# Kernel tuning notes

Measured on AMD Instinct MI355X. Metric: run time of the kernel, lower is better.

Reference implementation:

```python
"""Hybrid streaming-encoder residual block (DEPTH layers, post-norm DeepNorm).

Each layer:
  mixer sublayer : one combined input projection of the residual stream x, partitioned into
                   (a) Conformer convolution branch (GLU -> causal depthwise conv w31 -> LayerNorm -> swish -> pointwise),
                   (b) DSA-style sparse attention branch (lightweight ReLU indexer selects top-k chunk-causal keys,
                       which are gathered and attended with rotary softmax attention),
                   (c) per-channel sigmoid gate logits, one D_MODEL-wide gate per branch.
                   Branches are projected to D_MODEL, gated, summed, and passed through one output projection.
                   x <- LayerNorm(alpha * x + mixer(x))
  channel mixer  : squared-ReLU MLP, x <- LayerNorm(alpha * x + mlp(x))
Input  x: (BATCH, SEQ, D_MODEL) float32; per-layer parameters stacked on a leading DEPTH axis.
Output  : (BATCH, SEQ, D_MODEL).
"""
import jax, jax.numpy as jnp
from jax import lax
import numpy as np

D_MODEL = 1024
BATCH = 8
SEQ = 4096
DEPTH = 1

CHUNK = 64
Q_BLOCK = 64
D_CONV = D_MODEL // 2
CONV_WIDTH = 31
N_HEADS = 8
HEAD_DIM = 64
D_ATTN = N_HEADS * HEAD_DIM
N_IDX_HEADS = 8
IDX_DIM = 64
TOPK_MAX = 256
D_FF = 4 * D_MODEL
N_BRANCHES = 2
ROPE_THETA = 10000.0
LN_EPS = 1e-5
NEG_INF = -1e30
DEEPNORM_ALPHA = (2.0 * DEPTH) ** 0.25
DEEPNORM_BETA = (8.0 * DEPTH) ** -0.25
IN_SPLIT_SIZES = (D_CONV, D_CONV, D_ATTN, D_ATTN, D_ATTN,
                  N_IDX_HEADS * IDX_DIM, IDX_DIM, N_IDX_HEADS, D_MODEL, D_MODEL)
D_IN = sum(IN_SPLIT_SIZES)


def layer_norm(x, g, b):
    xf = x.astype(jnp.float32)
    mu = jnp.mean(xf, axis=-1, keepdims=True)
    var = jnp.mean(jnp.square(xf - mu), axis=-1, keepdims=True)
    return ((xf - mu) * lax.rsqrt(var + LN_EPS) * g.astype(jnp.float32)
            + b.astype(jnp.float32)).astype(x.dtype)


def rope(x, pos):
    """Rotary embedding over the full last dim. x: [B, T, H, d], pos: [T]."""
    d = x.shape[-1]
    inv_freq = ROPE_THETA ** (-jnp.arange(0, d, 2, dtype=jnp.float32) / d)
    ang = pos.astype(jnp.float32)[:, None] * inv_freq[None, :]
    cos = jnp.cos(ang)[:, None, :]
    sin = jnp.sin(ang)[:, None, :]
    xf = x.astype(jnp.float32)
    x1, x2 = xf[..., : d // 2], xf[..., d // 2:]
    return jnp.concatenate([x1 * cos - x2 * sin, x2 * cos + x1 * sin], axis=-1).astype(x.dtype)


def conformer_conv_branch(a, b, dw_w, dw_b, ln_g, ln_b, w_out):
    """a, b: [B, T, D_CONV] GLU halves from the combined projection."""
    u = a * jax.nn.sigmoid(b)
    u = lax.conv_general_dilated(
        u, dw_w[:, None, :].astype(u.dtype), window_strides=(1,),
        padding=[(CONV_WIDTH - 1, 0)],
        dimension_numbers=('NWC', 'WIO', 'NWC'),
        feature_group_count=D_CONV) + dw_b
    u = jax.nn.silu(layer_norm(u, ln_g, ln_b))
    return u @ w_out


def dsa_sparse_attention(q, k, v, qi, ki, wi, pos):
    """q,k,v: [B,L,H,hd] (rotary applied to q,k); qi: [B,L,HI,dI]; ki: [B,L,dI]; wi: [B,L,HI].
    Returns [B, L, H*hd]."""
    B, L = q.shape[0], q.shape[1]
    dt = q.dtype
    topk = min(TOPK_MAX, L // 4)
    n_blk = L // Q_BLOCK
    key_chunk = pos // CHUNK
    ki_f = ki.astype(jnp.float32)
    kv = jnp.concatenate([k, v], axis=-1)

    def to_blocks(t):
        return t.reshape(B, n_blk, Q_BLOCK, *t.shape[2:]).swapaxes(0, 1)

    def attend_block(args):
        qb, qib, wb, start = args
        q_chunk = (start + jnp.arange(Q_BLOCK)) // CHUNK
        admissible = key_chunk[None, :] <= q_chunk[:, None]
        logits = jnp.einsum('bqhd,bsd->bqhs', qib.astype(jnp.float32), ki_f) * (IDX_DIM ** -0.5)
        iscore = jnp.einsum('bqhs,bqh->bqs', jax.nn.relu(logits), wb.astype(jnp.float32))
        iscore = jnp.where(admissible[None], iscore, NEG_INF)
        _, idx = lax.top_k(iscore, topk)
        valid = (idx // CHUNK) <= q_chunk[None, :, None]
        kv_sel = jax.vmap(lambda kvb, ib: kvb[ib])(kv, idx)
        k_sel, v_sel = jnp.split(kv_sel, 2, axis=-1)
        s = jnp.einsum('bqhd,bqkhd->bhqk', qb.astype(jnp.float32),
                       k_sel.astype(jnp.float32)) * (HEAD_DIM ** -0.5)
        s = jnp.where(valid[:, None], s, NEG_INF)
        p = jax.nn.softmax(s, axis=-1).astype(dt)
        return jnp.einsum('bhqk,bqkhd->bqhd', p, v_sel)

    starts = jnp.arange(n_blk, dtype=jnp.int32) * Q_BLOCK
    o = lax.map(attend_block, (to_blocks(q), to_blocks(qi), to_blocks(wi), starts))
    return o.swapaxes(0, 1).reshape(B, L, N_HEADS * HEAD_DIM)


def setup_inputs(seed: int = 0) -> dict:
    key = jax.random.key(seed)
    ks = jax.random.split(key, 20)
    f32 = jnp.float32

    def nrm(k, shape, scale):
        return jax.random.normal(k, shape, f32) * scale

    def gain(k, n):
        return 1.0 + 0.05 * jax.random.normal(k, (DEPTH, n), f32)

    return {
        "x": jax.random.normal(ks[0], (BATCH, SEQ, D_MODEL), f32),
        "w_in": nrm(ks[1], (DEPTH, D_MODEL, D_IN), D_MODEL ** -0.5),
        "dw_w": nrm(ks[2], (DEPTH, CONV_WIDTH, D_CONV), CONV_WIDTH ** -0.5),
        "dw_b": nrm(ks[3], (DEPTH, D_CONV), 0.02),
        "conv_ln_g": gain(ks[4], D_CONV),
        "conv_ln_b": nrm(ks[5], (DEPTH, D_CONV), 0.02),
        "w_conv_out": nrm(ks[6], (DEPTH, D_CONV, D_MODEL), D_CONV ** -0.5),
        "idx_k_ln_g": gain(ks[7], IDX_DIM),
        "idx_k_ln_b": nrm(ks[8], (DEPTH, IDX_DIM), 0.02),
        "w_attn_out": nrm(ks[9], (DEPTH, D_ATTN, D_MODEL), D_ATTN ** -0.5),
        "gate_b": nrm(ks[10], (DEPTH, N_BRANCHES, D_MODEL), 0.02),
        "w_out": nrm(ks[11], (DEPTH, D_MODEL, D_MODEL), DEEPNORM_BETA * D_MODEL ** -0.5),
        "ln1_g": gain(ks[12], D_MODEL),
        "ln1_b": nrm(ks[13], (DEPTH, D_MODEL), 0.02),
        "w_ff_in": nrm(ks[14], (DEPTH, D_MODEL, D_FF), D_MODEL ** -0.5),
        "w_ff_out": nrm(ks[15], (DEPTH, D_FF, D_MODEL), DEEPNORM_BETA * D_FF ** -0.5),
        "ln2_g": gain(ks[16], D_MODEL),
        "ln2_b": nrm(ks[17], (DEPTH, D_MODEL), 0.02),
    }


def reference(x, w_in, dw_w, dw_b, conv_ln_g, conv_ln_b, w_conv_out, idx_k_ln_g, idx_k_ln_b,
              w_attn_out, gate_b, w_out, ln1_g, ln1_b, w_ff_in, w_ff_out, ln2_g, ln2_b):
    B, L, _ = x.shape
    pos = jnp.arange(L, dtype=jnp.int32)
    split_points = np.cumsum(np.array(IN_SPLIT_SIZES))[:-1].tolist()
    for layer in range(DEPTH):
        proj = x @ w_in[layer]
        (conv_a, conv_b, q, k, v, qi, ki, wi, g_conv, g_attn) = jnp.split(proj, split_points, axis=-1)

        conv_out = conformer_conv_branch(conv_a, conv_b, dw_w[layer], dw_b[layer],
                                         conv_ln_g[layer], conv_ln_b[layer], w_conv_out[layer])

        q = rope(q.reshape(B, L, N_HEADS, HEAD_DIM), pos)
        k = rope(k.reshape(B, L, N_HEADS, HEAD_DIM), pos)
        v = v.reshape(B, L, N_HEADS, HEAD_DIM)
        qi = rope(qi.reshape(B, L, N_IDX_HEADS, IDX_DIM), pos)
        ki = rope(layer_norm(ki, idx_k_ln_g[layer], idx_k_ln_b[layer])[:, :, None, :], pos)[:, :, 0, :]
        wi = wi * (N_IDX_HEADS ** -0.5)
        attn = dsa_sparse_attention(q, k, v, qi, ki, wi, pos)
        attn_out = attn @ w_attn_out[layer]

        merged = (jax.nn.sigmoid(g_conv + gate_b[layer, 0]) * conv_out
                  + jax.nn.sigmoid(g_attn + gate_b[layer, 1]) * attn_out)
        mixer = merged @ w_out[layer]
        x = layer_norm(DEEPNORM_ALPHA * x + mixer, ln1_g[layer], ln1_b[layer])

        h = jnp.square(jax.nn.relu(x @ w_ff_in[layer]))
        x = layer_norm(DEEPNORM_ALPHA * x + h @ w_ff_out[layer], ln2_g[layer], ln2_b[layer])
    return x
```

## Files before the change

### kernel.hip

```cpp
#include <hip/hip_runtime.h>
#include <hip/hip_cooperative_groups.h>
#include <cstdio>
#include <cstdint>
namespace cg = cooperative_groups;
namespace pg8 {
#define PG8_LAS __attribute__((address_space(3)))
typedef unsigned short bf16_t;
typedef short bf16x8 __attribute__((ext_vector_type(8)));
typedef float f32x4 __attribute__((ext_vector_type(4)));
typedef unsigned u32x4 __attribute__((ext_vector_type(4)));
constexpr int BM = 256, BK = 64, HALF = 128, HTB = HALF * BK * 2  , STAGE_BYTES = 8 * HTB, NXCD = 8, WGM = 8;

__host__ __device__ __forceinline__ int lds_byte(int r, int c) { const int st = (r >> 4) * 2 + (c >> 5), rr = r & 15, cc = c & 31, ob = rr * 64 + cc * 2; return st * 1024 + (ob ^ (((ob >> 9) & 1) << 5)); }
__host__ __device__ __forceinline__ void stage_rc(int b, int& R, int& C) { const int st = b / 1024, sb = b % 1024, swz = sb ^ (((sb >> 9) & 1) << 5); R = (st >> 1) * 16 + swz / 64; C = (st & 1) * 32 + (swz % 64) / 2; }
__host__ __device__ __forceinline__ int perm32(int rho) { const int n = rho >> 4, i = rho & 15; return 8 * (i >> 2) + 4 * n + (i & 3); }

struct Unit { int pm, pn; };
struct Gemm { const bf16_t* A; const bf16_t* Bt; int M, N, K; };

struct StaticOrder {
    int nM, nN, nwg, G, c;
    __host__ __device__ void init(int M, int N, int G_, int c_) { nM = M / BM; nN = N / BM; nwg = nM * nN; G = G_; c = c_; }
    __host__ __device__ bool next(int i, Unit& u) const {
        const long L = (long)i * G + c; if (L >= nwg) return false;
// ... 74 lines not shown
        const int row0 = u.pm * BM + wr * 64 + fr; const int col0 = u.pn * BM + wc * 32 + 4 * fq;
#pragma unroll
        for (int ai = 0; ai < 2; ++ai)
#pragma unroll
            for (int m = 0; m < 4; ++m) { const size_t row = (size_t)(row0 + ai * HALF + m * 16);
#pragma unroll
                for (int bj = 0; bj < 2; ++bj)
#pragma unroll
                    for (int n = 0; n < 2; ++n) { const int col = col0 + bj * HALF + n * 16;
                        const f32x4 b = *(const f32x4*)(base + row * 1024 + col); const f32x4 a = acc[ai][bj][m][n];
                        *(f32x4*)(out + row * 1024 + col) = b * alpha + a; } }
    }
};

template <class Epi, class Sched, bool ALIGN_EPI = false, bool SP2 = false>
__device__ __forceinline__ void gemm_phase(PG8_LAS unsigned char* lds, const Gemm g, const Sched& S, const Epi& E) {
    const int tid = threadIdx.x, wid = __builtin_amdgcn_readfirstlane(tid >> 6), lane = tid & 63, wr = wid >> 2, wc = wid & 3, fr = lane & 15, fq = lane >> 4;
    const int K = g.K, nt = K / BK;
    unsigned voffA[2], voffB[2];
#pragma unroll
    for (int i = 0; i < 2; ++i) { int R, C; stage_rc(tid * 16 + i * 8192, R, C); const int Rb = Epi::PERM ? ((R & ~31) + perm32(R & 31)) : R;
        voffA[i] = (unsigned)(R * K + C) * 2u; voffB[i] = (unsigned)(Rb * K + C) * 2u; }
    const size_t kstep = (size_t)(BK * 2);
    const size_t hstep = (size_t)HALF * K * 2;
    const size_t tstep = 2 * hstep;
    const unsigned ldsw = (unsigned)wid * 1024u;
    const int aoff = lds_byte(wr * 64 + fr, fq * 8), boff = lds_byte(wc * 32 + fr, fq * 8);
#define PG8_SA(b, h) (((b) * 2 + (h)) * HTB)
#define PG8_SB(b, h) ((4 + (b) * 2 + (h)) * HTB)
#define PG8_STAGE(bufoff, gbase, voff) do { _Pragma("unroll") for (int _i = 0; _i < 2; ++_i) \
        __builtin_amdgcn_global_load_lds((const unsigned*)((const char*)(gbase) + (voff)[_i]), (PG8_LAS unsigned*)(lds + (bufoff) + ldsw + _i * 8192), 16, 0, 0); } while (0)
#define PG8_LDA(dst, b, h) do { _Pragma("unroll") for (int m = 0; m < 4; ++m) _Pragma("unroll") for (int k = 0; k < 2; ++k) dst[m][k] = *(const PG8_LAS bf16x8*)(lds + PG8_SA(b, h) + aoff + m * 2048 + k * 1024); } while (0)
#define PG8_LDB(dst, b, h) do { _Pragma("unroll") for (int n = 0; n < 2; ++n) _Pragma("unroll") for (int k = 0; k < 2; ++k) dst[n][k] = *(const PG8_LAS bf16x8*)(lds + PG8_SB(b, h) + boff + n * 2048 + k * 1024); } while (0)
#define PG8_MMA(ai, bj, At, Bt) do { __builtin_amdgcn_s_setprio(1); _Pragma("unroll") for (int m = 0; m < 4; ++m) _Pragma("unroll") for (int n = 0; n < 2; ++n) _Pragma("unroll") for (int k = 0; k < 2; ++k) \
        acc[ai][bj][m][n] = __builtin_amdgcn_mfma_f32_16x16x32_bf16(Bt[n][k], At[m][k], acc[ai][bj][m][n], 0, 0, 0); __builtin_amdgcn_s_setprio(0); } while (0)
#define PG8_WAIT_V(n) asm volatile("s_waitcnt vmcnt(" #n ")" ::: "memory")
#define PG8_WAIT_L(n) asm volatile("s_waitcnt lgkmcnt(" #n ")" ::: "memory")
#define PG8_BAR __builtin_amdgcn_s_barrier()
#define PG8_SCHED __builtin_amdgcn_sched_barrier(0)
    Unit cur, nxt; int ui = 0;
    if (!S.next(0, cur)) return;
    f32x4 acc[2][2][4][2];
#pragma unroll
    for (int a = 0; a < 2; ++a)
#pragma unroll
        for (int b = 0; b < 2; ++b)
#pragma unroll
            for (int m = 0; m < 4; ++m)
#pragma unroll
                for (int n = 0; n < 2; ++n) acc[a][b][m][n] = (f32x4){0.f, 0.f, 0.f, 0.f};
    bf16x8 At[4][2], B0[2][2], B1[2][2];
    const char* cA = (const char*)g.A + (size_t)cur.pm * tstep; const char* cB = (const char*)g.Bt + (size_t)cur.pn * tstep;
    S.a_ready(cur);
    if constexpr (SP2) {
        PG8_STAGE(PG8_SB(0, 0), cB, voffB); PG8_STAGE(PG8_SB(0, 1), cB + hstep, voffB); PG8_STAGE(PG8_SA(0, 0), cA, voffA); PG8_STAGE(PG8_SA(0, 1), cA + hstep, voffA);
        if (wr == 1) PG8_BAR;
        PG8_WAIT_V(2); PG8_BAR;
        PG8_STAGE(PG8_SB(1, 0), cB + kstep, voffB); PG8_STAGE(PG8_SA(1, 0), cA + kstep, voffA); PG8_STAGE(PG8_SB(1, 1), cB + hstep + kstep, voffB);
        PG8_WAIT_V(6); PG8_BAR;
    } else {
        PG8_STAGE(PG8_SB(0, 0), cB, voffB); PG8_STAGE(PG8_SA(0, 0), cA, voffA); PG8_STAGE(PG8_SB(0, 1), cB + hstep, voffB); PG8_STAGE(PG8_SA(0, 1), cA + hstep, voffA);
        if (wr == 1) PG8_BAR;
        PG8_WAIT_V(4); PG8_BAR;
        PG8_STAGE(PG8_SB(1, 0), cB + kstep, voffB); PG8_STAGE(PG8_SA(1, 0), cA + kstep, voffA); PG8_STAGE(PG8_SB(1, 1), cB + hstep + kstep, voffB);
        PG8_WAIT_V(6); PG8_BAR;
    }
    for (;;) {
        const bool has_next = S.next(ui + 1, nxt);
        const char* nA = has_next ? (const char*)g.A + (size_t)nxt.pm * tstep : cA; const char* nB = has_next ? (const char*)g.Bt + (size_t)nxt.pn * tstep : cB;
        for (int t = 0; t < nt; t += 2) {
            const bool last = (t == nt - 2);
            const char* a1 = cA + (size_t)(t + 1) * kstep;
            const char* a2 = last ? nA : cA + (size_t)(t + 2) * kstep; const char* b2 = last ? nB : cB + (size_t)(t + 2) * kstep;
            const char* a3 = a2 + kstep; const char* b3 = b2 + kstep;
            if (last && has_next) S.a_ready(nxt);
            if constexpr (SP2) {
            PG8_LDB(B0, 0, 0); PG8_LDB(B1, 0, 1); PG8_SCHED; PG8_LDA(At, 0, 0); PG8_STAGE(PG8_SA(1, 1), a1 + hstep, voffA);
            PG8_WAIT_V(8); PG8_WAIT_L(0); PG8_BAR; PG8_MMA(0, 0, At, B0); PG8_MMA(0, 1, At, B1); PG8_BAR; PG8_SCHED;
            PG8_LDA(At, 0, 1); PG8_STAGE(PG8_SB(0, 0), b2, voffB); PG8_STAGE(PG8_SB(0, 1), b2 + hstep, voffB); PG8_STAGE(PG8_SA(0, 0), a2, voffA);
            PG8_WAIT_V(8); PG8_WAIT_L(0); PG8_BAR; PG8_MMA(1, 0, At, B0); PG8_MMA(1, 1, At, B1); PG8_BAR; PG8_SCHED;
            PG8_LDB(B0, 1, 0); PG8_LDB(B1, 1, 1); PG8_SCHED; PG8_LDA(At, 1, 0); PG8_STAGE(PG8_SA(0, 1), a2 + hstep, voffA);
            PG8_WAIT_V(8); PG8_WAIT_L(0); PG8_BAR; PG8_MMA(0, 0, At, B0); PG8_MMA(0, 1, At, B1); PG8_BAR; PG8_SCHED;
            PG8_LDA(At, 1, 1); PG8_STAGE(PG8_SB(1, 0), b3, voffB); PG8_STAGE(PG8_SB(1, 1), b3 + hstep, voffB); PG8_STAGE(PG8_SA(1, 0), a3, voffA);
            PG8_WAIT_V(8); PG8_WAIT_L(0); PG8_BAR; PG8_MMA(1, 0, At, B0); PG8_MMA(1, 1, At, B1); PG8_BAR; PG8_SCHED;
            } else {
            PG8_LDB(B0, 0, 0); PG8_SCHED; PG8_LDA(At, 0, 0); PG8_STAGE(PG8_SA(1, 1), a1 + hstep, voffA);
            PG8_WAIT_L(8); PG8_BAR; PG8_WAIT_L(0); PG8_MMA(0, 0, At, B0); PG8_BAR; PG8_SCHED;
            PG8_LDB(B1, 0, 1); PG8_STAGE(PG8_SB(0, 0), b2, voffB);
            PG8_BAR; PG8_WAIT_L(0); PG8_MMA(0, 1, At, B1); PG8_BAR;
            PG8_LDA(At, 0, 1); PG8_STAGE(PG8_SA(0, 0), a2, voffA);
            PG8_BAR; PG8_WAIT_L(0); PG8_MMA(1, 0, At, B0); PG8_BAR; PG8_SCHED;
            PG8_STAGE(PG8_SB(0, 1), b2 + hstep, voffB);
            PG8_WAIT_V(6); PG8_BAR; PG8_MMA(1, 1, At, B1); PG8_BAR;
            PG8_LDB(B0, 1, 0); PG8_SCHED; PG8_LDA(At, 1, 0); PG8_STAGE(PG8_SA(0, 1), a2 + hstep, voffA);
            PG8_WAIT_L(8); PG8_BAR; PG8_WAIT_L(0); PG8_MMA(0, 0, At, B0); PG8_BAR; PG8_SCHED;
            PG8_LDB(B1, 1, 1); PG8_STAGE(PG8_SB(1, 0), b3, voffB);
            PG8_BAR; PG8_WAIT_L(0); PG8_MMA(0, 1, At, B1); PG8_BAR;
            PG8_LDA(At, 1, 1); PG8_STAGE(PG8_SA(1, 0), a3, voffA);
            PG8_BAR; PG8_WAIT_L(0); PG8_MMA(1, 0, At, B0); PG8_BAR; PG8_SCHED;
            PG8_STAGE(PG8_SB(1, 1), b3 + hstep, voffB);
            PG8_WAIT_V(6); PG8_BAR; PG8_MMA(1, 1, At, B1); PG8_BAR;
            }
        }
        if constexpr (ALIGN_EPI) { if (wr == 0) PG8_BAR; }
        if constexpr (!Epi::AFTER_DRAIN) { E(acc, cur, wr, wc, fr, fq); S.done(cur); }
        if (!has_next) break;
#pragma unroll
        for (int a = 0; a < 2; ++a)
#pragma unroll
            for (int b = 0; b < 2; ++b)
#pragma unroll
                for (int m = 0; m < 4; ++m)
#pragma unroll
                    for (int n = 0; n < 2; ++n) acc[a][b][m][n] = (f32x4){0.f, 0.f, 0.f, 0.f};
        cur = nxt; cA = nA; cB = nB; ++ui;
        if constexpr (ALIGN_EPI) { if (wr == 1) PG8_BAR; }
    }
    PG8_WAIT_V(0);
    if constexpr (!ALIGN_EPI) { if (wr == 0) PG8_BAR; }
    PG8_BAR;
    if constexpr (Epi::AFTER_DRAIN) { E.fused(acc, cur, wr, wc, fr, fq, lds, wid, lane); S.done(cur); }
#undef PG8_SA
#undef PG8_SB
#undef PG8_STAGE
#undef PG8_LDA
#undef PG8_LDB
#undef PG8_MMA
#undef PG8_WAIT_V
#undef PG8_WAIT_L
#undef PG8_BAR
#undef PG8_SCHED
}
}

#define GAS __attribute__((address_space(1)))
#define LAS __attribute__((address_space(3)))
typedef unsigned short bf16;
typedef unsigned v4u __attribute__((ext_vector_type(4)));
typedef unsigned v2u __attribute__((ext_vector_type(2)));
typedef float f32x4 __attribute__((ext_vector_type(4)));
typedef float f32x16 __attribute__((ext_vector_type(16)));
typedef short bf16x8 __attribute__((ext_vector_type(8)));
typedef short s16x4 __attribute__((ext_vector_type(4)));
typedef unsigned long long u64;

constexpr int NB = 8, SEQ = 4096, M = NB * SEQ, DM = 1024, DC = 512, DA = 512, NH = 8, HD = 64, FF = 4096;
constexpr int NIN = 5192, NPROJ = 5376;
constexpr int PC_A = 0, PC_B = 512, PC_Q = 1024, PC_K = 1536, PC_V = 2048, PC_QI = 2560, PC_GC = 3072, PC_GA = 4096, PC_KI = 5120, PC_WI = 5184;
constexpr float LN_EPS = 1e-5f;
constexpr float DN_ALPHA = 1.189207115002721f;
constexpr float C2 = 0.125f * 1.4426950408889634f;
constexpr int NWAVES = 8, NTHREADS = 512;
constexpr int LDS_BYTES = 147456;

constexpr size_t MiB = 1u << 20;
constexpr size_t WS_CTL = 0;
constexpr size_t WS_WIN = 1 * MiB, WS_WCO = 12 * MiB, WS_WAO = 13 * MiB, WS_WO = 14 * MiB, WS_WF1 = 16 * MiB, WS_WF2 = 24 * MiB;
constexpr size_t WS_PROJ = 32 * MiB;
constexpr size_t WS_XB = 368 * MiB;
constexpr size_t WS_CU = 432 * MiB;
constexpr size_t WS_AT = 464 * MiB;
constexpr size_t WS_X1 = 32 * MiB;
constexpr size_t WS_X1B = 160 * MiB;
constexpr size_t WS_H = 224 * MiB;
constexpr size_t WS_END = 512 * MiB;
constexpr size_t DO_BM = 0, DO_KIR = 16 * MiB, DO_WIS = 20 * MiB;

__device__ __forceinline__ unsigned f2bf(float f) { unsigned u = __builtin_bit_cast(unsigned, f); return (u + 0x7fffu + ((u >> 16) & 1u)) >> 16; }
__device__ __forceinline__ unsigned pk2(float lo, float hi) { return f2bf(lo) | (f2bf(hi) << 16); }
__device__ __forceinline__ float bflo(unsigned w) { return __builtin_bit_cast(float, w << 16); }
__device__ __forceinline__ float bfhi(unsigned w) { return __builtin_bit_cast(float, w & 0xffff0000u); }
__device__ __forceinline__ float bf2f(bf16 b) { return __builtin_bit_cast(float, (unsigned)b << 16); }
__device__ __forceinline__ float wave_sum(float v) {
#pragma unroll
    for (int o = 1; o < 64; o <<= 1) v += __shfl_xor(v, o);
    return v;
}
__device__ __forceinline__ float sigm(float v) { return __builtin_amdgcn_rcpf(1.0f + __builtin_amdgcn_exp2f(-1.4426950408889634f * v)); }
__device__ __forceinline__ int crow(int r, int hi) { return (r & 3) + 8 * (r >> 2) + 4 * hi; }
#define LDS_WAIT() asm volatile("s_waitcnt lgkmcnt(0)" ::: "memory")

struct Params {
    const float* x; const float* w_in; const float* dw_w; const float* dw_b; const float* cln_g; const float* cln_b; const float* w_co;
    const float* kln_g; const float* kln_b; const float* w_ao; const float* gate_b; const float* w_o; const float* ln1_g; const float* ln1_b;
    const float* w_f1; const float* w_f2; const float* ln2_g; const float* ln2_b;
    float* out; unsigned char* ws;
};

__device__ __forceinline__ int win_src_col(int n) { return n < 3072 ? n : (n < 5120 ? n + 72 : (n < 5192 ? n - 2048 : -1)); }
template <bool MAPWIN>
__device__ __forceinline__ void transpose_item(const float* W, int K, int Nsrc, int Nnew, bf16* WT, LAS float* scr, int item, int lane) {
    const int nblk = Nnew / 32, kb = item / nblk, nb = item % nblk, k0 = 64 * kb, n0 = 32 * nb;
    const int nn = n0 + (lane & 31); const int sc = MAPWIN ? win_src_col(nn) : nn;
#pragma unroll 8
    for (int i = 0; i < 32; ++i) { const int kk = 2 * i + (lane >> 5); scr[kk * 33 + (lane & 31)] = sc >= 0 ? W[(size_t)(k0 + kk) * Nsrc + sc] : 0.f; }
    LDS_WAIT(); asm volatile("" ::: "memory");
    const int c = lane & 7;
#pragma unroll
    for (int j = 0; j < 4; ++j) { const int n = (lane >> 3) + 8 * j; const LAS float* s = scr + (8 * c) * 33 + n;
        v4u o; o.x = pk2(s[0 * 33], s[1 * 33]); o.y = pk2(s[2 * 33], s[3 * 33]); o.z = pk2(s[4 * 33], s[5 * 33]); o.w = pk2(s[6 * 33], s[7 * 33]);
        *(v4u*)(WT + (size_t)(n0 + n) * K + k0 + 8 * c) = o; }
    LDS_WAIT(); asm volatile("" ::: "memory");
}
__device__ __forceinline__ void phase0(const Params& p, LAS unsigned char* lds, int gw, int NGW, int wave, int lane) {
    LAS float* scr = (LAS float*)(lds + wave * 16384);
    bf16* WinT = (bf16*)(p.ws + WS_WIN); bf16* WcoT = (bf16*)(p.ws + WS_WCO); bf16* WaoT = (bf16*)(p.ws + WS_WAO); bf16* WoT = (bf16*)(p.ws + WS_WO);
    bf16* Wf1T = (bf16*)(p.ws + WS_WF1); bf16* Wf2T = (bf16*)(p.ws + WS_WF2);
    constexpr int I_IN = (DM / 64) * (NPROJ / 32), I_CO = (DC / 64) * (DM / 32), I_AO = I_CO, I_O = (DM / 64) * (DM / 32), I_F1 = (DM / 64) * (FF / 32), I_F2 = (FF / 64) * (DM / 32);
    constexpr int NITEMS = I_IN + I_CO + I_AO + I_O + I_F1 + I_F2;
    for (int it = gw; it < NITEMS; it += NGW) {
        int r = it;
        if (r < I_IN) { transpose_item<true>(p.w_in, DM, NIN, NPROJ, WinT, scr, r, lane); continue; } r -= I_IN;
        if (r < I_CO) { transpose_item<false>(p.w_co, DC, DM, DM, WcoT, scr, r, lane); continue; } r -= I_CO;
        if (r < I_AO) { transpose_item<false>(p.w_ao, DA, DM, DM, WaoT, scr, r, lane); continue; } r -= I_AO;
        if (r < I_O) { transpose_item<false>(p.w_o, DM, DM, DM, WoT, scr, r, lane); continue; } r -= I_O;
        if (r < I_F1) { transpose_item<false>(p.w_f1, DM, FF, FF, Wf1T, scr, r, lane); continue; } r -= I_F1;
        transpose_item<false>(p.w_f2, FF, DM, DM, Wf2T, scr, r, lane);
    }
    bf16* xb = (bf16*)(p.ws + WS_XB);
    for (int m = gw; m < M; m += NGW) {
        const f32x4* xr = (const f32x4*)(p.x + (size_t)m * DM) + lane; u64* o8 = (u64*)(xb + (size_t)m * DM) + lane;
#pragma unroll
        for (int j = 0; j < 4; ++j) { const f32x4 v = xr[64 * j]; o8[64 * j] = (u64)pk2(v[0], v[1]) | ((u64)pk2(v[2], v[3]) << 32); }
    }
}

__device__ __forceinline__ void rope8(v4u& w, const float* cs, const float* sn, bool second, float scale) {
    v4u pw; pw.x = __shfl_xor(w.x, 4); pw.y = __shfl_xor(w.y, 4); pw.z = __shfl_xor(w.z, 4); pw.w = __shfl_xor(w.w, 4);
    float own[8] = {bflo(w.x), bfhi(w.x), bflo(w.y), bfhi(w.y), bflo(w.z), bfhi(w.z), bflo(w.w), bfhi(w.w)};
    float oth[8] = {bflo(pw.x), bfhi(pw.x), bflo(pw.y), bfhi(pw.y), bflo(pw.z), bfhi(pw.z), bflo(pw.w), bfhi(pw.w)};
    float o[8];
#pragma unroll
    for (int i = 0; i < 8; ++i) o[i] = (second ? (own[i] * cs[i] + oth[i] * sn[i]) : (own[i] * cs[i] - oth[i] * sn[i])) * scale;
    w.x = pk2(o[0], o[1]); w.y = pk2(o[2], o[3]); w.z = pk2(o[4], o[5]); w.w = pk2(o[6], o[7]);
}
__device__ __forceinline__ void sincos_rev(float ang, float& s, float& c) {
    double t = (double)ang * 0.15915494309189535; t -= __builtin_rint(t); const float rev = (float)t;
    s = __builtin_amdgcn_sinf(rev); c = __builtin_amdgcn_cosf(rev);
}
__device__ __forceinline__ void phase2a(const Params& p, int gw, int NGW, int lane) {
    bf16* proj = (bf16*)(p.ws + WS_PROJ);
    bf16* kir = (bf16*)((unsigned char*)p.out + DO_KIR); float* wis = (float*)((unsigned char*)p.out + DO_WIS);
    float invf[8];
#pragma unroll
    for (int i = 0; i < 8; ++i) invf[i] = (float)::exp2(-(double)((lane & 3) * 8 + i) * (13.287712379549449 / 32.0));
    const float invf1 = (float)::exp2(-(double)(lane & 31) * (13.287712379549449 / 32.0));
    const float kg = p.kln_g[lane], kb = p.kln_b[lane];
    const bool second = (lane & 7) >= 4;
    for (int tok = gw; tok < M; tok += NGW) {
        bf16* row = proj + (size_t)tok * NPROJ; const float pos = (float)(tok & (SEQ - 1));
        float cs[8], sn[8];
#pragma unroll
        for (int i = 0; i < 8; ++i) sincos_rev(pos * invf[i], sn[i], cs[i]);
        v4u q = *(const v4u*)(row + PC_Q + lane * 8), k = *(const v4u*)(row + PC_K + lane * 8), qi = *(const v4u*)(row + PC_QI + lane * 8);
        const float kiv = bf2f(row[PC_KI + lane]);
        const float wv = lane < 8 ? bf2f(row[PC_WI + lane]) : 0.f;
        rope8(q, cs, sn, second, C2); rope8(k, cs, sn, second, 1.f); rope8(qi, cs, sn, second, 1.f);
        *(v4u*)(row + PC_Q + lane * 8) = q; *(v4u*)(row + PC_K + lane * 8) = k; *(v4u*)(row + PC_QI + lane * 8) = qi;
        const float mean = wave_sum(kiv) * (1.f / 64.f); const float d = kiv - mean; const float var = wave_sum(d * d) * (1.f / 64.f);
        const float y = d * (1.0f / sqrtf(var + LN_EPS)) * kg + kb;
        float s1, c1; sincos_rev(pos * invf1, s1, c1);
        const float oth = __shfl_xor(y, 32);
        const float yo = lane < 32 ? (y * c1 - oth * s1) : (y * c1 + oth * s1);
        kir[(size_t)tok * 64 + lane] = (bf16)f2bf(yo);
        if (lane < 8) wis[(size_t)tok * 8 + lane] = wv * 0.04419417382415922f;
    }
}

__device__ __forceinline__ void phase2b(const Params& p, LAS unsigned char* lds, int bid, int nblk, int tid, int wave, int lane) {
    const bf16* proj = (const bf16*)(p.ws + WS_PROJ); bf16* cu = (bf16*)(p.ws + WS_CU);
    LAS float* U = (LAS float*)lds;
    float w[31];
#pragma unroll
    for (int j = 0; j < 31; ++j) w[j] = p.dw_w[j * DC + tid];
    const float bias = p.dw_b[tid];
    constexpr int TT = 32, NTILE = M / TT;
    for (int tile = bid; tile < NTILE; tile += nblk) {
        const int tok0 = tile * TT; const int t0 = tok0 & (SEQ - 1);
        __syncthreads();
        for (int r = (tid >> 6); r < 62; r += 8) {
            const int c8 = (tid & 63) * 8; f32x4 u0 = {0.f, 0.f, 0.f, 0.f}, u1 = {0.f, 0.f, 0.f, 0.f};
            if (t0 - 30 + r >= 0) {
                const bf16* row = proj + (size_t)(tok0 - 30 + r) * NPROJ;
                const v4u a = *(const v4u*)(row + PC_A + c8), b = *(const v4u*)(row + PC_B + c8);
                u0[0] = bflo(a.x) * sigm(bflo(b.x)); u0[1] = bfhi(a.x) * sigm(bfhi(b.x)); u0[2] = bflo(a.y) * sigm(bflo(b.y)); u0[3] = bfhi(a.y) * sigm(bfhi(b.y));
                u1[0] = bflo(a.z) * sigm(bflo(b.z)); u1[1] = bfhi(a.z) * sigm(bfhi(b.z)); u1[2] = bflo(a.w) * sigm(bflo(b.w)); u1[3] = bfhi(a.w) * sigm(bfhi(b.w));
            }
            *(LAS f32x4*)(U + r * DC + c8) = u0; *(LAS f32x4*)(U + r * DC + c8 + 4) = u1;
        }
        __syncthreads();
        float o[TT];
#pragma unroll
        for (int t = 0; t < TT; ++t) o[t] = bias;
#pragma unroll
        for (int r = 0; r < 62; ++r) { const float v = U[r * DC + tid];
#pragma unroll
            for (int t = 0; t < TT; ++t) { if (r - t >= 0 && r - t <= 30) o[t] += w[r - t] * v; } }
#pragma unroll
        for (int t = 0; t < TT; ++t) U[t * DC + tid] = o[t];
        __syncthreads();
#pragma unroll
        for (int i = 0; i < 4; ++i) { const int t = wave * 4 + i;
            const f32x4 a = *(const LAS f32x4*)(U + t * DC + lane * 8), b = *(const LAS f32x4*)(U + t * DC + lane * 8 + 4);
            const float mean = wave_sum((a[0] + a[1]) + (a[2] + a[3]) + (b[0] + b[1]) + (b[2] + b[3])) * (1.f / DC);
            const f32x4 da = a - mean, db = b - mean;
            const float var = wave_sum((da[0] * da[0] + da[1] * da[1]) + (da[2] * da[2] + da[3] * da[3]) + (db[0] * db[0] + db[1] * db[1]) + (db[2] * db[2] + db[3] * db[3])) * (1.f / DC);
// ... 54 lines not shown
    }
    LAS float* SC = (LAS float*)lds;
    const int r = lane & 31, h = lane >> 5;
    {
        const int hh = (r >> 2) & 1, reg = (r & 3) + 4 * (r >> 3), ql = (reg >> 3) + 2 * hh, head = reg & 7;
        bf16x8 af[2][4]; float wv[2][2][8];
#pragma unroll
        for (int rb = 0; rb < 2; ++rb) { const bf16* src = proj + (q0 + rb * 4 + ql) * NPROJ + PC_QI + head * 64 + 32 * h;
#pragma unroll
            for (int s = 0; s < 4; ++s) af[rb][s] = *(const bf16x8*)(src + 8 * s);
#pragma unroll
            for (int e = 0; e < 2; ++e) { const float* wsrc = wis + (q0 + rb * 4 + 2 * h + e) * 8; const f32x4 w0 = *(const f32x4*)wsrc, w1 = *(const f32x4*)(wsrc + 4);
#pragma unroll
                for (int i = 0; i < 4; ++i) { wv[rb][e][i] = w0[i]; wv[rb][e][4 + i] = w1[i]; } } }
        const int nct = S / 32;
        for (int ct = wave; ct < nct; ct += 8) {
            const bf16* ksrc = kir + (rowbase + ct * 32 + r) * 64 + 32 * h;
            bf16x8 bfr[4];
#pragma unroll
            for (int s = 0; s < 4; ++s) bfr[s] = *(const bf16x8*)(ksrc + 8 * s);
#pragma unroll
            for (int rb = 0; rb < 2; ++rb) { f32x16 acc;
#pragma unroll
                for (int i = 0; i < 16; ++i) acc[i] = 0.f;
#pragma unroll
                for (int s = 0; s < 4; ++s) acc = __builtin_amdgcn_mfma_f32_32x32x16_bf16(af[rb][s], bfr[s], acc, 0, 0, 0);
#pragma unroll
                for (int e = 0; e < 2; ++e) { float sum = 0.f;
#pragma unroll
                    for (int i = 0; i < 8; ++i) sum += wv[rb][e][i] * __builtin_fmaxf(acc[8 * e + i], 0.f);
                    SC[(rb * 4 + 2 * h + e) * 4096 + ct * 32 + r] = sum; } }
        }
    }
    __syncthreads();
    {
        const LAS float* sc = SC + wave * 4096; u64 mine;
        if (S <= 1024) mine = select_row<16>(sc, S, lane);
        else if (S <= 2048) mine = select_row<32>(sc, S, lane);
        else if (S <= 3072) mine = select_row<48>(sc, S, lane);
        else mine = select_row<64>(sc, S, lane);
        bm[(q0 + wave) * 64 + lane] = mine;
    }
    __syncthreads();
}
__device__ __forceinline__ void phase3(const Params& p, LAS unsigned char* lds, int bid, int nblk, int tid, int wave, int lane) {
    for (int pr = bid; pr < 2048; pr += nblk) {
        const int cp = pr & 31, sub = (pr >> 5) & 7, b = pr >> 8;
        idx_tile(p, lds, b, cp, sub, tid, wave, lane);
        idx_tile(p, lds, b, 63 - cp, sub, tid, wave, lane);
    }
}

__device__ __forceinline__ s16x4 vtr(const LAS unsigned char* p) { typedef short v4i16_t __attribute__((ext_vector_type(4))); return __builtin_bit_cast(s16x4, __builtin_amdgcn_ds_read_tr16_b64_v4i16((LAS v4i16_t*)p)); }
__device__ __forceinline__ unsigned cvtpk(float lo, float hi) { unsigned r; asm volatile("v_cvt_pk_bf16_f32 %0, %1, %2" : "=v"(r) : "v"(lo), "v"(hi)); return r; }
__device__ __forceinline__ void attn_unit(const Params& p, LAS unsigned char* lds, int b, int h, int qb, int tid, int wid, int lane) {
    const bf16* proj = (const bf16*)(p.ws + WS_PROJ); const u64* bm = (const u64*)((const unsigned char*)p.out + DO_BM); bf16* attn = (bf16*)(p.ws + WS_AT);
    const int r32 = lane & 31, hi = lane >> 5;
    const size_t rowbase = (size_t)b * SEQ; const int q0 = qb * 256;
    LAS unsigned char* Kl = lds; LAS unsigned char* Vl = lds + 8192; LAS float* wsf = (LAS float*)(lds + 16384) + wid * 64; LAS bf16* stg = (LAS bf16*)(lds + 16384 + 2048) + wid * 2048;
    const bf16* Qw = proj + (rowbase + q0 + wid * 32) * NPROJ + PC_Q + h * 64;
    bf16x8 qr[4];
#pragma unroll
    for (int d0 = 0; d0 < 4; ++d0) qr[d0] = *(const bf16x8*)(Qw + (size_t)r32 * NPROJ + d0 * 16 + hi * 8);
    const int NT = 4 * (qb + 1);
    const bf16* ksrc = proj + (rowbase + lane) * NPROJ + PC_K + h * 64 + wid * 8;
    const bf16* vsrc = proj + (rowbase + 16 * (wid & 3) + (lane >> 2)) * NPROJ + PC_V + h * 64 + (wid >> 2) * 32 + (lane & 3) * 8;
    const u64* bmq = bm + (rowbase + q0 + wid * 32 + r32) * 64;
    const LAS unsigned char* vb = Vl + ((lane >> 4) & 1) * 32 + (lane & 3) * 8 + (4 * hi + ((lane & 15) >> 2)) * 64;
    float m = -1e30f, l = 0.f; f32x16 o0, o1;
#pragma unroll
    for (int i = 0; i < 16; ++i) { o0[i] = 0.f; o1[i] = 0.f; }
    v4u kreg = *(const v4u*)ksrc, vreg = *(const v4u*)vsrc, mw4 = {0u, 0u, 0u, 0u};
    for (int t = 0; t < NT; ++t) {
        __syncthreads();
        *(LAS v4u*)(Kl + wid * 1024 + lane * 16) = kreg; *(LAS v4u*)(Vl + wid * 1024 + lane * 16) = vreg;
        __syncthreads();
        if (t + 1 < NT) { kreg = *(const v4u*)(ksrc + (size_t)(t + 1) * 64 * NPROJ); vreg = *(const v4u*)(vsrc + (size_t)(t + 1) * 64 * NPROJ); }
        if ((t & 1) == 0) mw4 = *(const v4u*)(bmq + t);
        unsigned lo = (t & 1) ? mw4.z : mw4.x, hw = (t & 1) ? mw4.w : mw4.y;
        lo >>= 4 * hi; hw >>= 4 * hi;
        f32x16 c0, c1;
#pragma unroll
        for (int r = 0; r < 16; ++r) { const int bp = (r & 3) + 8 * (r >> 2); c0[r] = ((lo >> bp) & 1u) ? 0.f : -1e30f; c1[r] = ((hw >> bp) & 1u) ? 0.f : -1e30f; }
#pragma unroll
        for (int d0 = 0; d0 < 4; ++d0) {
            const bf16x8 k0 = *(const LAS bf16x8*)(Kl + (2 * d0 + hi) * 1024 + r32 * 16), k1 = *(const LAS bf16x8*)(Kl + (2 * d0 + hi) * 1024 + r32 * 16 + 512);
            c0 = __builtin_amdgcn_mfma_f32_32x32x16_bf16(k0, qr[d0], c0, 0, 0, 0); c1 = __builtin_amdgcn_mfma_f32_32x32x16_bf16(k1, qr[d0], c1, 0, 0, 0);
        }
        float rm = __builtin_fmaxf(c0[0], c1[0]);
#pragma unroll
        for (int r = 1; r < 16; ++r) rm = __builtin_fmaxf(rm, __builtin_fmaxf(c0[r], c1[r]));
        rm = __builtin_fmaxf(rm, __shfl_xor(rm, 32));
        const float mn = __builtin_fmaxf(m, rm); const float alpha = __builtin_amdgcn_exp2f(m - mn);
        m = mn; l *= alpha;
        if (__any(alpha != 1.0f)) {
            if (hi == 0) wsf[r32] = alpha;
#pragma unroll
            for (int r = 0; r < 16; ++r) { const float f = wsf[crow(r, hi)]; o0[r] *= f; o1[r] *= f; }
        }
        float ps = 0.f;
#pragma unroll
        for (int r = 0; r < 16; ++r) { c0[r] = __builtin_amdgcn_exp2f(c0[r] - mn); c1[r] = __builtin_amdgcn_exp2f(c1[r] - mn); ps += c0[r] + c1[r]; }
        l += ps;
        v4u pw[4];
#pragma unroll
        for (int ks = 0; ks < 2; ++ks) {
            pw[ks] = (v4u){cvtpk(c0[8 * ks + 0], c0[8 * ks + 1]), cvtpk(c0[8 * ks + 2], c0[8 * ks + 3]), cvtpk(c0[8 * ks + 4], c0[8 * ks + 5]), cvtpk(c0[8 * ks + 6], c0[8 * ks + 7])};
            pw[2 + ks] = (v4u){cvtpk(c1[8 * ks + 0], c1[8 * ks + 1]), cvtpk(c1[8 * ks + 2], c1[8 * ks + 3]), cvtpk(c1[8 * ks + 4], c1[8 * ks + 5]), cvtpk(c1[8 * ks + 6], c1[8 * ks + 7])};
        }
#pragma unroll
        for (int ks = 0; ks < 4; ++ks) {
            const s16x4 a0 = vtr(vb + ks * 1024), a1 = vtr(vb + ks * 1024 + 512), b0 = vtr(vb + 4096 + ks * 1024), b1 = vtr(vb + 4096 + ks * 1024 + 512);
            const bf16x8 v0 = (bf16x8){a0[0], a0[1], a0[2], a0[3], a1[0], a1[1], a1[2], a1[3]}, v1 = (bf16x8){b0[0], b0[1], b0[2], b0[3], b1[0], b1[1], b1[2], b1[3]};
            const bf16x8 pa = __builtin_bit_cast(bf16x8, pw[ks]);
            o0 = __builtin_amdgcn_mfma_f32_32x32x16_bf16(pa, v0, o0, 0, 0, 0); o1 = __builtin_amdgcn_mfma_f32_32x32x16_bf16(pa, v1, o1, 0, 0, 0);
        }
    }
    l += __shfl_xor(l, 32);
    if (hi == 0) wsf[32 + r32] = l;
#pragma unroll
    for (int r = 0; r < 16; ++r) { const float rl = __builtin_amdgcn_rcpf(wsf[32 + crow(r, hi)]); const int orow = crow(r, hi);
        stg[orow * 64 + r32] = (bf16)f2bf(o0[r] * rl); stg[orow * 64 + 32 + r32] = (bf16)f2bf(o1[r] * rl); }
    bf16* Ow = attn + (rowbase + q0 + wid * 32) * DA + h * 64;
#pragma unroll
    for (int i = 0; i < 4; ++i) { const int row = i * 8 + (lane >> 3), ch = lane & 7; const v4u v = *(const LAS v4u*)(stg + row * 64 + ch * 8); *(v4u*)(Ow + (size_t)row * DA + ch * 8) = v; }
}
__device__ __forceinline__ void phase4(const Params& p, LAS unsigned char* lds, int vcu, int tid, int wid, int lane) {
    for (int v = vcu; v < 256; v += gridDim.x) {
        const int bh = v >> 2, s = v & 3;
#pragma unroll 1
        for (int i = 0; i < 4; ++i) { const int qb = (i == 0) ? s : (i == 1) ? 7 - s : (i == 2) ? 8 + s : 15 - s; attn_unit(p, lds, bh >> 3, bh & 7, qb, tid, wid, lane); }
    }
}

template <bool WB> __device__ __forceinline__ void ln_rows(const float* src, float* dst, bf16* dstb, const float* g, const float* bta, int gw, int NGW, int lane) {
    f32x4 gv[4], bv[4];
#pragma unroll
    for (int j = 0; j < 4; ++j) { gv[j] = ((const f32x4*)g)[lane + 64 * j]; bv[j] = ((const f32x4*)bta)[lane + 64 * j]; }
    for (int m = gw; m < M; m += NGW) {
        const f32x4* xr = (const f32x4*)(src + (size_t)m * DM) + lane; f32x4 v[4]; float s = 0.f;
#pragma unroll
        for (int j = 0; j < 4; ++j) { v[j] = xr[64 * j]; s += (v[j][0] + v[j][1]) + (v[j][2] + v[j][3]); }
        const float mean = wave_sum(s) * (1.f / DM); float s2 = 0.f;
#pragma unroll
        for (int j = 0; j < 4; ++j) { v[j] = v[j] - mean; s2 += (v[j][0] * v[j][0] + v[j][1] * v[j][1]) + (v[j][2] * v[j][2] + v[j][3] * v[j][3]); }
        const float rstd = 1.f / sqrtf(wave_sum(s2) * (1.f / DM) + LN_EPS);
        f32x4* orow = (f32x4*)(dst + (size_t)m * DM) + lane;
#pragma unroll
        for (int j = 0; j < 4; ++j) { const f32x4 y = v[j] * rstd * gv[j] + bv[j]; orow[64 * j] = y;
            if (WB) ((u64*)(dstb + (size_t)m * DM))[lane + 64 * j] = (u64)pk2(y[0], y[1]) | ((u64)pk2(y[2], y[3]) << 32); }
    }
}

__global__ void __launch_bounds__(NTHREADS, 2) fwd_kernel(Params p) {
    extern __shared__ __attribute__((aligned(16))) unsigned char lds_raw[];
    cg::grid_group grid = cg::this_grid();
    LAS unsigned char* lds = (LAS unsigned char*)lds_raw;
    const int tid = threadIdx.x, lane = tid & 63, wave = __builtin_amdgcn_readfirstlane(tid >> 6);
    const int G = gridDim.x, bid = blockIdx.x;
    const int vcu = (G % 8 == 0) ? (bid % 8) * (G / 8) + bid / 8 : bid;
    const int gw = vcu * NWAVES + wave, NGW = G * NWAVES;
    unsigned char* ws = p.ws;
    bf16* proj = (bf16*)(ws + WS_PROJ);

    phase0(p, lds, gw, NGW, wave, lane);
    grid.sync();
    {
        pg8::Gemm g{(const bf16*)(ws + WS_XB), (const bf16*)(ws + WS_WIN), M, NPROJ, DM}; pg8::StaticOrder S; S.init(M, NPROJ, G, bid);
        pg8::EpiBf16<0> E{proj, NPROJ};
        pg8::gemm_phase<pg8::EpiBf16<0>, pg8::StaticOrder, true, true>(lds, g, S, E);
    }
    grid.sync();
    phase2a(p, gw, NGW, lane);
    phase2b(p, lds, vcu, G, tid, wave, lane);
    grid.sync();
    phase3(p, lds, vcu, G, tid, wave, lane);
    grid.sync();
    phase4(p, lds, vcu, tid, wave, lane);
    grid.sync();
    {
        pg8::Gemm g{(const bf16*)(ws + WS_CU), (const bf16*)(ws + WS_WCO), M, DM, DC}; pg8::StaticOrder S; S.init(M, DM, G, bid);
        pg8::EpiGate1 E{p.out, proj + PC_GC, NPROJ, p.gate_b};
        pg8::gemm_phase<pg8::EpiGate1, pg8::StaticOrder, true, true>(lds, g, S, E);
    }
    __syncthreads();
    {
        pg8::Gemm g{(const bf16*)(ws + WS_AT), (const bf16*)(ws + WS_WAO), M, DM, DA}; pg8::StaticOrder S; S.init(M, DM, G, bid);
        pg8::EpiGate2 E{p.out, (bf16*)(ws + WS_XB), proj + PC_GA, NPROJ, p.gate_b + DM};
        pg8::gemm_phase<pg8::EpiGate2, pg8::StaticOrder, true, true>(lds, g, S, E);
    }
    grid.sync();
    {
        pg8::Gemm g{(const bf16*)(ws + WS_XB), (const bf16*)(ws + WS_WO), M, DM, DM}; pg8::StaticOrder S; S.init(M, DM, G, bid);
        pg8::EpiResid E{p.x, p.out, DN_ALPHA};
        pg8::gemm_phase<pg8::EpiResid, pg8::StaticOrder, true, true>(lds, g, S, E);
    }
    grid.sync();
    ln_rows<true>(p.out, (float*)(ws + WS_X1), (bf16*)(ws + WS_X1B), p.ln1_g, p.ln1_b, gw, NGW, lane);
    grid.sync();
    {
        pg8::Gemm g{(const bf16*)(ws + WS_X1B), (const bf16*)(ws + WS_WF1), M, FF, DM}; pg8::StaticOrder S; S.init(M, FF, G, bid);
        pg8::EpiBf16<2> E{(bf16*)(ws + WS_H), FF};
        pg8::gemm_phase<pg8::EpiBf16<2>, pg8::StaticOrder, true, true>(lds, g, S, E);
    }
    grid.sync();
    {
        pg8::Gemm g{(const bf16*)(ws + WS_H), (const bf16*)(ws + WS_WF2), M, DM, FF}; pg8::StaticOrder S; S.init(M, DM, G, bid);
        pg8::EpiResid E{(const float*)(ws + WS_X1), p.out, DN_ALPHA};
        pg8::gemm_phase<pg8::EpiResid, pg8::StaticOrder, true, true>(lds, g, S, E);
    }
    grid.sync();
    ln_rows<false>(p.out, p.out, nullptr, p.ln2_g, p.ln2_b, gw, NGW, lane);
}

extern "C" void kernel_launch(void* const* d_in, const int* in_sizes, int n_in, void* d_out, int out_size, void* d_ws, size_t ws_size, hipStream_t stream) {
    static int grid = 0;
    if (grid == 0) {
        if (n_in != 18 || in_sizes[0] != M * DM || out_size != M * DM || ws_size < WS_END) { fprintf(stderr, "kernel_launch: unexpected shapes (n_in %d, in0 %d, out %d, ws %zu)\n", n_in, n_in > 0 ? in_sizes[0] : -1, out_size, ws_size); grid = -1; return; }
        int dev = 0, cus = 0, per_cu = 0;
        if (hipGetDevice(&dev) != hipSuccess || hipDeviceGetAttribute(&cus, hipDeviceAttributeMultiprocessorCount, dev) != hipSuccess) { grid = -1; return; }
        if (hipFuncSetAttribute((const void*)fwd_kernel, hipFuncAttributeMaxDynamicSharedMemorySize, LDS_BYTES) != hipSuccess) { fprintf(stderr, "kernel_launch: hipFuncSetAttribute failed\n"); grid = -1; return; }
        if (hipOccupancyMaxActiveBlocksPerMultiprocessor(&per_cu, (const void*)fwd_kernel, NTHREADS, LDS_BYTES) != hipSuccess || per_cu < 1) { fprintf(stderr, "kernel_launch: occupancy query says %d\n", per_cu); (void)hipGetLastError(); per_cu = 1; }
        grid = cus;
    }
    if (grid < 0) return;
    Params p{};
    p.x = (const float*)d_in[0]; p.w_in = (const float*)d_in[1]; p.dw_w = (const float*)d_in[2]; p.dw_b = (const float*)d_in[3]; p.cln_g = (const float*)d_in[4]; p.cln_b = (const float*)d_in[5];
    p.w_co = (const float*)d_in[6]; p.kln_g = (const float*)d_in[7]; p.kln_b = (const float*)d_in[8]; p.w_ao = (const float*)d_in[9]; p.gate_b = (const float*)d_in[10]; p.w_o = (const float*)d_in[11];
    p.ln1_g = (const float*)d_in[12]; p.ln1_b = (const float*)d_in[13]; p.w_f1 = (const float*)d_in[14]; p.w_f2 = (const float*)d_in[15]; p.ln2_g = (const float*)d_in[16]; p.ln2_b = (const float*)d_in[17];
    p.out = (float*)d_out; p.ws = (unsigned char*)d_ws;
    void* args[] = {&p};
    hipError_t e = hipLaunchCooperativeKernel((const void*)fwd_kernel, dim3(grid), dim3(NTHREADS), args, LDS_BYTES, stream);
    if (e != hipSuccess) fprintf(stderr, "kernel_launch: cooperative launch failed: %s (grid %d)\n", hipGetErrorString(e), grid);
}
```

Measured before the change: 2.349 ms.

## Replace cooperative grid syncs with hierarchical per-XCD atomic barrier and double grid

```diff
diff --git a/kernel.hip b/kernel.hip
--- a/kernel.hip
+++ b/kernel.hip
@@ -250,6 +250,9 @@
 constexpr float C2 = 0.125f * 1.4426950408889634f;
 constexpr int NWAVES = 8, NTHREADS = 512;
 constexpr int LDS_BYTES = 147456;
+constexpr int MISC_OFF = 131072 + 320;
+constexpr int CW_BAR = 4096;
+constexpr size_t CTL_ZERO_BYTES = 65536;
 
 constexpr size_t MiB = 1u << 20;
 constexpr size_t WS_CTL = 0;
@@ -610,6 +613,74 @@
     }
 }
 
+#define XB_TMO      128
+#define XB_XCNT(j)  (256  + 64 * (j))
+#define XB_XSUB(j)  (1280 + 64 * (j))
+#define XB_XGEN(j)  (2304 + 64 * (j))
+#define XB_TOP      3328
+#define XB_TOPGEN   3392
+#define XCD_BAR_WORDS 3456
+#define XB_SPIN_CAP (1u << 18)
+
+__device__ __forceinline__ unsigned xb_ld(unsigned* p)              { return __hip_atomic_load(p, __ATOMIC_RELAXED, __HIP_MEMORY_SCOPE_AGENT); }
+__device__ __forceinline__ unsigned xb_add(unsigned* p, unsigned v) { return __hip_atomic_fetch_add(p, v, __ATOMIC_RELAXED, __HIP_MEMORY_SCOPE_AGENT); }
+__device__ __forceinline__ unsigned xb_xcc_id() { return (unsigned)__builtin_amdgcn_s_getreg((3 << 11) | 20) & 0xFu; }
+#define XB_SPIN(cond, bar) do { unsigned _sp = 0; while (cond) { __builtin_amdgcn_s_sleep(1); \
+    if ((++_sp & 255u) == 0u) { if (xb_ld(&(bar)[XB_TMO])) break; if (_sp > XB_SPIN_CAP) { atomicAdd(&(bar)[XB_TMO], 1u); break; } } } } while (0)
+
+struct XcdBarrier {
+    unsigned* bar; unsigned x;
+    volatile LAS unsigned* st;
+};
+
+__device__ __forceinline__ XcdBarrier xcd_barrier_post(unsigned* bar, volatile LAS unsigned* st) {
+    XcdBarrier b; b.bar = bar; b.x = xb_xcc_id(); b.st = st;
+    if (threadIdx.x == 0) (void)xb_add(&bar[XB_XCNT(b.x)], 1u);
+    return b;
+}
+__device__ __forceinline__ void xcd_barrier_complete(unsigned* bar, unsigned x, unsigned& nloc, unsigned& nx) {
+    const unsigned G = gridDim.x * gridDim.y * gridDim.z;
+    unsigned sum, cnt, mine, sp = 0u;
+    for (;;) {
+        sum = 0u; cnt = 0u; mine = 0u;
+#pragma unroll
+        for (unsigned j = 0; j < 16; ++j) { const unsigned c = xb_ld(&bar[XB_XCNT(j)]); sum += c; cnt += (c > 0u) ? 1u : 0u; mine = (j == x) ? c : mine; }
+        if (sum == G) break;
+        __builtin_amdgcn_s_sleep(1);
+        if ((++sp & 255u) == 0u) { if (xb_ld(&bar[XB_TMO])) break; if (sp > XB_SPIN_CAP) { atomicAdd(&bar[XB_TMO], 1u); break; } }
+    }
+    nloc = mine > 0u ? mine : 1u; nx = cnt > 0u ? cnt : 1u;
+}
+
+__device__ __forceinline__ void xcd_barrier(const XcdBarrier& b) {
+    asm volatile("s_waitcnt vmcnt(0)" ::: "memory");
+    __syncthreads();
+    if (threadIdx.x == 0) {
+        unsigned* bar = b.bar;
+        __builtin_amdgcn_s_waitcnt(0);
+        unsigned nloc = b.st[0], nx = b.st[1];
+        if (nloc == 0u) { xcd_barrier_complete(bar, b.x, nloc, nx); b.st[0] = nloc; b.st[1] = nx; }
+        const unsigned old = xb_add(&bar[XB_XSUB(b.x)], 1u);
+        const unsigned gen = old / nloc;
+        if (old + 1u == (gen + 1u) * nloc) {
+            __builtin_amdgcn_fence(__ATOMIC_RELEASE, "agent");
+            asm volatile("s_waitcnt vmcnt(0)" ::: "memory");
+            const unsigned og = xb_add(&bar[XB_TOP], 1u);
+            const unsigned tg = og / nx;
+            if (og + 1u == (tg + 1u) * nx) xb_add(&bar[XB_TOPGEN], 1u);
+            else XB_SPIN(xb_ld(&bar[XB_TOPGEN]) == tg, bar);
+            __builtin_amdgcn_fence(__ATOMIC_ACQUIRE, "agent");
+            xb_add(&bar[XB_XGEN(b.x)], 1u);
+            asm volatile("s_waitcnt vmcnt(0)" ::: "memory");
+        } else {
+            XB_SPIN(xb_ld(&bar[XB_XGEN(b.x)]) == gen, bar);
+            __builtin_amdgcn_fence(__ATOMIC_ACQUIRE, "agent");
+            asm volatile("s_waitcnt vmcnt(0)" ::: "memory");
+        }
+    }
+    __syncthreads();
+}
+
 __global__ void __launch_bounds__(NTHREADS, 2) fwd_kernel(Params p) {
     extern __shared__ __attribute__((aligned(16))) unsigned char lds_raw[];
     cg::grid_group grid = cg::this_grid();
@@ -620,6 +691,10 @@
     const int gw = vcu * NWAVES + wave, NGW = G * NWAVES;
     unsigned char* ws = p.ws;
     bf16* proj = (bf16*)(ws + WS_PROJ);
+    volatile LAS unsigned* MISC = (volatile LAS unsigned*)(lds + MISC_OFF);
+    if (tid < 32) MISC[tid] = 0u;
+    __syncthreads();
+    XcdBarrier bar = xcd_barrier_post((unsigned*)(ws + WS_CTL) + CW_BAR, MISC + 8);
 
     phase0(p, lds, gw, NGW, wave, lane);
     grid.sync();
@@ -628,14 +703,14 @@
         pg8::EpiBf16<0> E{proj, NPROJ};
         pg8::gemm_phase<pg8::EpiBf16<0>, pg8::StaticOrder, true, true>(lds, g, S, E);
     }
-    grid.sync();
+    xcd_barrier(bar);
     phase2a(p, gw, NGW, lane);
     phase2b(p, lds, vcu, G, tid, wave, lane);
-    grid.sync();
+    xcd_barrier(bar);
     phase3(p, lds, vcu, G, tid, wave, lane);
-    grid.sync();
+    xcd_barrier(bar);
     phase4(p, lds, vcu, tid, wave, lane);
-    grid.sync();
+    xcd_barrier(bar);
     {
         pg8::Gemm g{(const bf16*)(ws + WS_CU), (const bf16*)(ws + WS_WCO), M, DM, DC}; pg8::StaticOrder S; S.init(M, DM, G, bid);
         pg8::EpiGate1 E{p.out, proj + PC_GC, NPROJ, p.gate_b};
@@ -647,27 +722,27 @@
         pg8::EpiGate2 E{p.out, (bf16*)(ws + WS_XB), proj + PC_GA, NPROJ, p.gate_b + DM};
         pg8::gemm_phase<pg8::EpiGate2, pg8::StaticOrder, true, true>(lds, g, S, E);
     }
-    grid.sync();
+    xcd_barrier(bar);
     {
         pg8::Gemm g{(const bf16*)(ws + WS_XB), (const bf16*)(ws + WS_WO), M, DM, DM}; pg8::StaticOrder S; S.init(M, DM, G, bid);
         pg8::EpiResid E{p.x, p.out, DN_ALPHA};
         pg8::gemm_phase<pg8::EpiResid, pg8::StaticOrder, true, true>(lds, g, S, E);
     }
-    grid.sync();
+    xcd_barrier(bar);
     ln_rows<true>(p.out, (float*)(ws + WS_X1), (bf16*)(ws + WS_X1B), p.ln1_g, p.ln1_b, gw, NGW, lane);
-    grid.sync();
+    xcd_barrier(bar);
     {
         pg8::Gemm g{(const bf16*)(ws + WS_X1B), (const bf16*)(ws + WS_WF1), M, FF, DM}; pg8::StaticOrder S; S.init(M, FF, G, bid);
         pg8::EpiBf16<2> E{(bf16*)(ws + WS_H), FF};
         pg8::gemm_phase<pg8::EpiBf16<2>, pg8::StaticOrder, true, true>(lds, g, S, E);
     }
-    grid.sync();
+    xcd_barrier(bar);
     {
         pg8::Gemm g{(const bf16*)(ws + WS_H), (const bf16*)(ws + WS_WF2), M, DM, FF}; pg8::StaticOrder S; S.init(M, DM, G, bid);
         pg8::EpiResid E{(const float*)(ws + WS_X1), p.out, DN_ALPHA};
         pg8::gemm_phase<pg8::EpiResid, pg8::StaticOrder, true, true>(lds, g, S, E);
     }
-    grid.sync();
+    xcd_barrier(bar);
     ln_rows<false>(p.out, p.out, nullptr, p.ln2_g, p.ln2_b, gw, NGW, lane);
 }
 
@@ -679,9 +754,10 @@
         if (hipGetDevice(&dev) != hipSuccess || hipDeviceGetAttribute(&cus, hipDeviceAttributeMultiprocessorCount, dev) != hipSuccess) { grid = -1; return; }
         if (hipFuncSetAttribute((const void*)fwd_kernel, hipFuncAttributeMaxDynamicSharedMemorySize, LDS_BYTES) != hipSuccess) { fprintf(stderr, "kernel_launch: hipFuncSetAttribute failed\n"); grid = -1; return; }
         if (hipOccupancyMaxActiveBlocksPerMultiprocessor(&per_cu, (const void*)fwd_kernel, NTHREADS, LDS_BYTES) != hipSuccess || per_cu < 1) { fprintf(stderr, "kernel_launch: occupancy query says %d\n", per_cu); (void)hipGetLastError(); per_cu = 1; }
-        grid = cus;
+        grid = cus * per_cu;
     }
     if (grid < 0) return;
+    if (hipMemsetAsync((char*)d_ws + WS_CTL, 0, CTL_ZERO_BYTES, stream) != hipSuccess) { fprintf(stderr, "kernel_launch: hipMemsetAsync failed\n"); return; }
     Params p{};
     p.x = (const float*)d_in[0]; p.w_in = (const float*)d_in[1]; p.dw_w = (const float*)d_in[2]; p.dw_b = (const float*)d_in[3]; p.cln_g = (const float*)d_in[4]; p.cln_b = (const float*)d_in[5];
     p.w_co = (const float*)d_in[6]; p.kln_g = (const float*)d_in[7]; p.kln_b = (const float*)d_in[8]; p.w_ao = (const float*)d_in[9]; p.gate_b = (const float*)d_in[10]; p.w_o = (const float*)d_in[11];
```

New measurement: 2.154 ms. -8.3%, faster.
